# Kernel optimization log

Measured on AMD Instinct MI355X. Metric: run time of the kernel, lower is better.

The kernel has to match this reference:

```python
import jax, jax.numpy as jnp
from jax import lax
import numpy as np

D_MODEL = 1024
BATCH = 4
SEQ = 4096
DEPTH = 4
DEC_BATCH = 8
DEC_SEQ = 32

CHUNK = 64
NORM_EPS = 1e-6
GLA_HEADS = 4
GLA_DK = D_MODEL // 2
GLA_DV = D_MODEL
GLA_HK = GLA_DK // GLA_HEADS
GLA_HV = GLA_DV // GLA_HEADS
GLA_RANK = 16
GLA_TAU = 16.0
LRU_WIDTH = D_MODEL
LRU_BLOCKS = 8
LRU_BS = LRU_WIDTH // LRU_BLOCKS
CONV_WIDTH = 4
LRU_C = 8.0
RWKV_WIDTH = D_MODEL
RWKV_HD = 64
RWKV_HEADS = RWKV_WIDTH // RWKV_HD
DECAY_RANK = 64
AAA_RANK = 64
RWKV_GN_EPS = 64e-5
SHIFT_WIDTH = 3 * RWKV_WIDTH + DECAY_RANK + AAA_RANK
N_BRANCH = 3
SPLITS = (GLA_DK, GLA_DK, GLA_DV, GLA_RANK, GLA_DV, LRU_WIDTH, LRU_WIDTH, SHIFT_WIDTH, RWKV_WIDTH, N_BRANCH * D_MODEL)
SPLIT_IDX = tuple(int(s) for s in np.cumsum(SPLITS)[:-1])
D_IN = int(sum(SPLITS))
RWKV_SPLIT_IDX = (RWKV_WIDTH, 2 * RWKV_WIDTH, 3 * RWKV_WIDTH, 3 * RWKV_WIDTH + DECAY_RANK)


def rmsnorm(x, g):
    xf = x.astype(jnp.float32)
    y = xf * lax.rsqrt(jnp.mean(xf * xf, axis=-1, keepdims=True) + NORM_EPS)
    return (y * g.astype(jnp.float32)).astype(x.dtype)


def gla_branch(q, k, v, gd, w_gup, b_g, norm_g, s0):
    f32 = jnp.float32
    B, L, _ = q.shape
    log_a = jax.nn.log_sigmoid(gd.astype(f32) @ w_gup.astype(f32) + b_g.astype(f32)) / GLA_TAU
    c = CHUNK if L % CHUNK == 0 else L
    n = L // c

    def to_blocks(t, hd):
        return t.astype(f32).reshape(B, n, c, GLA_HEADS, hd).transpose(1, 0, 3, 2, 4)

    qb = to_blocks(q, GLA_HK) * (GLA_HK ** -0.5)
    kb = to_blocks(k, GLA_HK)
    vb = to_blocks(v, GLA_HV)
    ab = to_blocks(log_a, GLA_HK)
    causal = jnp.tril(jnp.ones((c, c), dtype=bool))[:, :, None]

    def step(S, blk):
        qc, kc, vc, ac = blk
        b = jnp.cumsum(ac, axis=2)
        diff = b[:, :, :, None, :] - b[:, :, None, :, :]
        decay = jnp.exp(jnp.where(causal, diff, -jnp.inf))
        scores = jnp.einsum('bhid,bhjd,bhijd->bhij', qc, kc, decay)
        o = (jnp.einsum('bhid,bhde->bhie', qc * jnp.exp(b), S)
             + jnp.einsum('bhij,bhje->bhie', scores, vc))
        b_end = b[:, :, -1:, :]
        S = (S * jnp.exp(b_end)[:, :, 0, :, None]
             + jnp.einsum('bhjd,bhje->bhde', kc * jnp.exp(b_end - b), vc))
        return S, o

    S, o = lax.scan(step, s0.astype(f32), (qb, kb, vb, ab))
    o = o.transpose(1, 0, 3, 2, 4).reshape(B, L, GLA_HEADS, GLA_HV)
    o = o * lax.rsqrt(jnp.mean(o * o, axis=-1, keepdims=True) + NORM_EPS)
    o = o * norm_g.astype(f32).reshape(GLA_HEADS, GLA_HV)
    return o.reshape(B, L, GLA_DV), S


def rglru_branch(xb, conv_w, conv_b, w_a, b_a, w_x, b_x, lam, conv0, h0):
    f32 = jnp.float32
    B, L, W = xb.shape
    xp = jnp.concatenate([conv0.astype(f32), xb.astype(f32)], axis=1)
    cw = conv_w.astype(f32)
    xc = sum(xp[:, t:t + L] * cw[t] for t in range(CONV_WIDTH)) + conv_b.astype(f32)
    new_conv = xp[:, L:]
    xblk = xc.reshape(B, L, LRU_BLOCKS, LRU_BS)
    r = jax.nn.sigmoid(jnp.einsum('blni,nij->blnj', xblk, w_a.astype(f32)).reshape(B, L, W) + b_a.astype(f32))
    i = jax.nn.sigmoid(jnp.einsum('blni,nij->blnj', xblk, w_x.astype(f32)).reshape(B, L, W) + b_x.astype(f32))
    log_a = -LRU_C * r * jax.nn.softplus(-lam.astype(f32))
    a = jnp.exp(log_a)
    u = jnp.sqrt(-jnp.expm1(2.0 * log_a)) * (i * xc)

    def comb(lft, rgt):
        a1, b1 = lft
        a2, b2 = rgt
        return a1 * a2, a2 * b1 + b2

    a_cum, h = lax.associative_scan(comb, (a, u), axis=1)
    h = h + a_cum * h0.astype(f32)[:, None, :]
    return h, new_conv, h[:, -1]


def rwkv7_branch(proj, shift0, mu, w0, w_up, a0, a_up, k_k, k_a, r_k, gn_w, gn_b, s0):
    f32 = jnp.float32
    B, L, _ = proj.shape
    pf = proj.astype(f32)
    prev = jnp.concatenate([shift0.astype(f32)[:, None, :], pf[:, :-1]], axis=1)
    xs = pf + (prev - pf) * mu.astype(f32)
    new_shift = proj[:, -1]
    r, k, v, wd, ad = jnp.split(xs, RWKV_SPLIT_IDX, axis=-1)
    w = w0.astype(f32) + jnp.tanh(wd) @ w_up.astype(f32)
    log_w = -jnp.exp(-jax.nn.softplus(-w) - 0.5)
    a = jax.nn.sigmoid(a0.astype(f32) + ad @ a_up.astype(f32))
    heads = lambda t: t.reshape(B, L, RWKV_HEADS, RWKV_HD)
    kk = heads(k * k_k.astype(f32))
    kk = kk * lax.rsqrt(jnp.sum(kk * kk, axis=-1, keepdims=True) + 1e-12)
    k = k * (1.0 + (a - 1.0) * k_a.astype(f32))
    rh, kh, vh, ah, wh = heads(r), heads(k), heads(v), heads(a), heads(jnp.exp(log_w))
    seq = (jnp.moveaxis(rh, 1, 0), jnp.moveaxis(wh, 1, 0), jnp.moveaxis(kh, 1, 0),
           jnp.moveaxis(vh, 1, 0), jnp.moveaxis(kk, 1, 0), jnp.moveaxis(ah, 1, 0))

    def step(S, inp):
        r_t, w_t, k_t, v_t, kk_t, a_t = inp
        sk = jnp.einsum('bhvk,bhk->bhv', S, kk_t)
        S = (S * w_t[:, :, None, :] - sk[..., None] * (kk_t * a_t)[:, :, None, :]
             + v_t[..., None] * k_t[:, :, None, :])
        return S, jnp.einsum('bhvk,bhk->bhv', S, r_t)

    S, y = lax.scan(step, s0.astype(f32), seq)
    y = jnp.moveaxis(y, 0, 1)
    mean = jnp.mean(y, axis=-1, keepdims=True)
    var = jnp.mean(jnp.square(y - mean), axis=-1, keepdims=True)
    y = ((y - mean) * lax.rsqrt(var + RWKV_GN_EPS) * gn_w.astype(f32).reshape(RWKV_HEADS, RWKV_HD)
         + gn_b.astype(f32).reshape(RWKV_HEADS, RWKV_HD))
    y = y + jnp.sum(rh * kh * r_k.astype(f32), axis=-1, keepdims=True) * vh
    return y.reshape(B, L, RWKV_WIDTH), new_shift, S


def run_trunk(x, gla0, lru_h0, lru_conv0, rwkv0, shift0, P):
    f32 = jnp.float32
    dt = x.dtype
    n_gla, n_h, n_conv, n_rw, n_shift = [], [], [], [], []
    for l in range(DEPTH):
        xn = rmsnorm(x, P['norm_g'][l])
        (q, k, v, gd, z_gla, xl, z_lru, rw, z_rw, gate_logits) = jnp.split(
            xn @ P['w_in'][l], SPLIT_IDX, axis=-1)
        o_gla, s_gla = gla_branch(q, k, v, gd, P['gla_w_gup'][l], P['gla_b_g'][l],
                                  P['gla_norm_g'][l], gla0[l])
        o_lru, conv_new, h_new = rglru_branch(xl, P['lru_conv_w'][l], P['lru_conv_b'][l],
                                              P['lru_w_a'][l], P['lru_b_a'][l], P['lru_w_x'][l],
                                              P['lru_b_x'][l], P['lru_lambda'][l],
                                              lru_conv0[l], lru_h0[l])
        o_rw, shift_new, s_rw = rwkv7_branch(rw, shift0[l], P['rwkv_mu'][l], P['rwkv_w0'][l],
                                             P['rwkv_w_up'][l], P['rwkv_a0'][l], P['rwkv_a_up'][l],
                                             P['rwkv_k_k'][l], P['rwkv_k_a'][l], P['rwkv_r_k'][l],
                                             P['rwkv_gn_w'][l], P['rwkv_gn_b'][l], rwkv0[l])
        g_a, g_b, g_c = jnp.split(jax.nn.sigmoid(gate_logits.astype(f32)), N_BRANCH, axis=-1)
        merged = (g_a * ((o_gla * jax.nn.silu(z_gla.astype(f32))) @ P['w_proj_gla'][l].astype(f32))
                  + g_b * ((o_lru * jax.nn.silu(z_lru.astype(f32))) @ P['w_proj_lru'][l].astype(f32))
                  + g_c * ((o_rw * jax.nn.silu(z_rw.astype(f32))) @ P['w_proj_rwkv'][l].astype(f32)))
        x = x + merged.astype(dt) @ P['w_out'][l]
        n_gla.append(s_gla.astype(dt))
        n_h.append(h_new.astype(dt))
        n_conv.append(conv_new.astype(dt))
        n_rw.append(s_rw.astype(dt))
        n_shift.append(shift_new.astype(dt))
    y = rmsnorm(x, P['final_norm_g'])
    return y, jnp.stack(n_gla), jnp.stack(n_h), jnp.stack(n_conv), jnp.stack(n_rw), jnp.stack(n_shift)


def setup_inputs(seed: int = 0) -> dict:
    key = jax.random.key(seed)
    ks = iter(jax.random.split(key, 48))
    f32 = jnp.float32

    def nrm(shape, s):
        return jax.random.normal(next(ks), shape, f32) * s

    def unif(shape, lo, hi):
        return jax.random.uniform(next(ks), shape, f32, lo, hi)

    x_prompt = nrm((BATCH, SEQ, D_MODEL), 1.0)
    x_sample = nrm((DEC_BATCH, DEC_SEQ, D_MODEL), 1.0)
    state_gla = nrm((DEPTH, DEC_BATCH, GLA_HEADS, GLA_HK, GLA_HV), 0.1)
    state_lru_h = nrm((DEPTH, DEC_BATCH, LRU_WIDTH), 0.5)
    state_lru_conv = nrm((DEPTH, DEC_BATCH, CONV_WIDTH - 1, LRU_WIDTH), 1.0)
    state_rwkv = nrm((DEPTH, DEC_BATCH, RWKV_HEADS, RWKV_HD, RWKV_HD), 0.1)
    state_rwkv_shift = nrm((DEPTH, DEC_BATCH, SHIFT_WIDTH), 1.0)
    norm_g = 1.0 + nrm((DEPTH, D_MODEL), 0.02)
    w_in = nrm((DEPTH, D_MODEL, D_IN), D_MODEL ** -0.5)
    gla_w_gup = nrm((DEPTH, GLA_RANK, GLA_DK), GLA_RANK ** -0.5)
    gla_b_g = 1.0 + nrm((DEPTH, GLA_DK), 0.1)
    gla_norm_g = 1.0 + nrm((DEPTH, GLA_DV), 0.02)
    lru_conv_w = nrm((DEPTH, CONV_WIDTH, LRU_WIDTH), CONV_WIDTH ** -0.5)
    lru_conv_b = nrm((DEPTH, LRU_WIDTH), 0.01)
    lru_w_a = nrm((DEPTH, LRU_BLOCKS, LRU_BS, LRU_BS), LRU_BS ** -0.5)
    lru_b_a = nrm((DEPTH, LRU_WIDTH), 0.01)
    lru_w_x = nrm((DEPTH, LRU_BLOCKS, LRU_BS, LRU_BS), LRU_BS ** -0.5)
    lru_b_x = nrm((DEPTH, LRU_WIDTH), 0.01)
    s = unif((DEPTH, LRU_WIDTH), 0.9, 0.999) ** (1.0 / LRU_C)
    lru_lambda = jnp.log(s) - jnp.log1p(-s)
    rwkv_mu = unif((DEPTH, SHIFT_WIDTH), 0.0, 1.0)
    rwkv_w0 = unif((DEPTH, RWKV_WIDTH), -6.0, -1.0)
    rwkv_w_up = nrm((DEPTH, DECAY_RANK, RWKV_WIDTH), 0.1 * DECAY_RANK ** -0.5)
    rwkv_a0 = nrm((DEPTH, RWKV_WIDTH), 0.1)
    rwkv_a_up = nrm((DEPTH, AAA_RANK, RWKV_WIDTH), AAA_RANK ** -0.5)
    rwkv_k_k = 0.85 + nrm((DEPTH, RWKV_WIDTH), 0.02)
# ... rest of the reference not shown
```

## Files before the change

kernel.hip:

```cpp
#include <hip/hip_runtime.h>
#include <hip/hip_cooperative_groups.h>
#include <cstdio>
namespace cg = cooperative_groups;

typedef unsigned short u16;
typedef __attribute__((ext_vector_type(8))) short bf16x8;
typedef __attribute__((ext_vector_type(4))) float f32x4;

#ifndef PROBE_DUP
#define PROBE_DUP 0
#endif
#ifndef MULTI_LAUNCH
#define MULTI_LAUNCH 0
#endif

constexpr int NTOK = 16640;
constexpr int NPT = 16384;
constexpr int DM = 1024;
constexpr int DIN = 12432;
constexpr int LDY = 6400;
constexpr int YQ = 0, YK = 512, YV = 1024, YGD = 2048, YXL = 2176, YRW = 3200;
constexpr int NMT = 130;
constexpr int NGJOB = 1056;

constexpr long O_YP = 0, O_YS = 16777216, O_GLAP = 17039360, O_LHP = 19136512, O_LCP = 19152896,
               O_RWP = 19202048, O_RSP = 20250624, O_GLAS = 20301824, O_LHS = 24496128, O_LCS = 24528896,
               O_RWS = 24627200, O_RSS = 26724352;

constexpr size_t al256(size_t x) { return (x + 255) & ~(size_t)255; }
constexpr size_t WS_X = 4096;
constexpr size_t WS_XN = al256(WS_X + (size_t)NTOK * DM * 4);
constexpr size_t WS_Y = al256(WS_XN + (size_t)NTOK * DM * 2);
constexpr size_t WS_WTIN = al256(WS_Y + (size_t)NTOK * LDY * 2 + 65536);
constexpr size_t WS_WTP = al256(WS_WTIN + (size_t)12544 * 1024 * 2);
constexpr size_t WS_WTLRU = al256(WS_WTP + (size_t)16 * 1024 * 1024 * 2);
constexpr size_t WS_WTRW = al256(WS_WTLRU + (size_t)4 * 2 * 8 * 16384 * 2);
constexpr size_t WS_OG = al256(WS_WTRW + (size_t)4 * 2 * 65536 * 2);
constexpr size_t WS_OL = al256(WS_OG + (size_t)NTOK * DM * 2);
constexpr size_t WS_OR = al256(WS_OL + (size_t)NTOK * DM * 2);
constexpr size_t WS_XC = al256(WS_OR + (size_t)NTOK * DM * 2);
constexpr size_t WS_GST = al256(WS_XC + (size_t)NTOK * DM * 2);
constexpr size_t WS_GDEC = al256(WS_GST + (size_t)NGJOB * 32768 * 2);
constexpr size_t WS_LLA = al256(WS_GDEC + (size_t)NGJOB * 128 * 4);
constexpr size_t WS_LVV = al256(WS_LLA + (size_t)NTOK * DM * 2);
constexpr size_t WS_LCH = al256(WS_LVV + (size_t)NTOK * DM * 2);
constexpr size_t WS_RWW = al256(WS_LCH + (size_t)256 * 1024 * 2 * 4);
constexpr size_t WS_RWA = al256(WS_RWW + (size_t)NTOK * DM * 4);
constexpr size_t WS_RT = al256(WS_RWA + (size_t)NTOK * DM * 2);
constexpr size_t WS_CSP = al256(WS_RT + (size_t)NTOK * 128 * 2);
constexpr size_t WS_CTL = al256(WS_CSP + 4096 * 4);
constexpr int CTL_CLAIM = 0;
constexpr int CTL_QP = 8 * 4096;
constexpr int CTL_QS = CTL_QP + 8;
constexpr int CTL_QG = CTL_QS + 8;
constexpr int CTL_ROLE = CTL_QG + 64;
constexpr int CTL_NCU = CTL_ROLE + 8 * 4096;
constexpr int CTL_WORDS = CTL_NCU + 8;
constexpr size_t WS_BAR = al256(WS_CTL + (size_t)CTL_WORDS * 4);
constexpr int HB_WORDS = 64 * 50;
constexpr size_t WS_END = al256(WS_BAR + (size_t)HB_WORDS * 4);

struct Params {
  const float* in[34];
  float* out;
  unsigned char* ws;
  int ph0, ph1;
};

struct Ctx { int tid, bid, nb; unsigned char* ws; float* out; };
#define TID (cx.tid)
#define BID (cx.bid)
#define NBLK (cx.nb)
extern __shared__ __attribute__((aligned(16))) unsigned char smem[];
constexpr int SMEM_CTL = 72 * 1024;
constexpr int SMEM_BYTES = SMEM_CTL + 64;

__device__ __forceinline__ u16 f2bf(float f) {
  unsigned u = __float_as_uint(f);
  u += 0x7fffu + ((u >> 16) & 1u);
  return (u16)(u >> 16);
}
__device__ __forceinline__ float bf2f(u16 h) { return __uint_as_float(((unsigned)h) << 16); }
__device__ __forceinline__ float sigmoidf_(float x) { return 1.f / (1.f + __expf(-x)); }
__device__ __forceinline__ float siluf_(float x) { return x / (1.f + __expf(-x)); }
__device__ __forceinline__ float logsigmoidf_(float x) { return fminf(x, 0.f) - __logf(1.f + __expf(-fabsf(x))); }

__device__ __forceinline__ float dppf(float x, const int ctrl) {
  return x;
}
#define DPP_ADD(x, ctrl) x += __int_as_float(__builtin_amdgcn_update_dpp(0, __float_as_int(x), ctrl, 0xF, 0xF, true))
__device__ __forceinline__ float row16_allsum(float x) {
  DPP_ADD(x, 0xB1);
  DPP_ADD(x, 0x4E);
  DPP_ADD(x, 0x141);
  DPP_ADD(x, 0x140);
  return x;
}
__device__ __forceinline__ float wave_allsum(float x) {
#pragma unroll
  for (int o = 32; o >= 1; o >>= 1) x += __shfl_xor(x, o);
  return x;
}

__device__ __forceinline__ void gemm_mainloop(const Ctx& cx, f32x4 (&acc)[4][4], const u16* Ag, int lda, const u16* Bg, int ldb, int K) {
  const int tid = TID, wid = tid >> 6, lane = tid & 63, wr = wid >> 1, wc = wid & 1, fr = lane & 15, fq = lane >> 4;
  const int nk = K >> 6;
  const int lr0 = tid >> 3, lc = ((tid & 7) ^ ((tid >> 4) & 7)) * 8;
  const u16* ga = Ag + (long)lr0 * lda + lc;
  const u16* gb = Bg + (long)lr0 * ldb + lc;
  const int swz = (fr >> 1) & 7;
#define G_ISSUE(kt_, buf_)                                                                                                   \
  {                                                                                                                          \
    unsigned char* d_ = smem + (buf_) * 32768 + tid * 16;                                                                    \
    _Pragma("unroll") for (int i = 0; i < 4; ++i) {                                                                          \
      __builtin_amdgcn_global_load_lds((const unsigned*)(ga + (long)(i * 32) * lda + (kt_) * 64),                            \
                                       (__attribute__((address_space(3))) unsigned*)(d_ + i * 4096), 16, 0, 0);              \
      __builtin_amdgcn_global_load_lds((const unsigned*)(gb + (long)(i * 32) * ldb + (kt_) * 64),                            \
                                       (__attribute__((address_space(3))) unsigned*)(d_ + 16384 + i * 4096), 16, 0, 0);      \
    }                                                                                                                        \
  }
  G_ISSUE(0, 0)
  asm volatile("s_waitcnt vmcnt(0)" ::: "memory");
  __syncthreads();
  for (int kt = 0; kt < nk; ++kt) {
    if (kt + 1 < nk) G_ISSUE(kt + 1, (kt + 1) & 1)
    const unsigned char* SA = smem + (kt & 1) * 32768;
    const unsigned char* SB = SA + 16384;
#pragma unroll
    for (int ks = 0; ks < 2; ++ks) {
      const int co = ((ks * 4 + fq) ^ swz) * 16;
      bf16x8 At[4], Bt[4];
#pragma unroll
      for (int m = 0; m < 4; ++m) At[m] = *(const bf16x8*)(SA + (wr * 64 + m * 16 + fr) * 128 + co);
#pragma unroll
      for (int n = 0; n < 4; ++n) Bt[n] = *(const bf16x8*)(SB + (wc * 64 + n * 16 + fr) * 128 + co);
#pragma unroll
      for (int m = 0; m < 4; ++m)
#pragma unroll
        for (int n = 0; n < 4; ++n) acc[m][n] = __builtin_amdgcn_mfma_f32_16x16x32_bf16(Bt[n], At[m], acc[m][n], 0, 0, 0);
    }
    asm volatile("s_waitcnt vmcnt(0)" ::: "memory");
    __syncthreads();
  }
#undef G_ISSUE
}
__device__ __forceinline__ void gemm_mainloop3(const Ctx& cx, f32x4 (&acc)[5][4], const u16* Ag, int lda, const u16* Bg, int ldb, int K) {
  const int tid = TID, wid = tid >> 6, lane = tid & 63, wr = wid >> 1, wc = wid & 1, fr = lane & 15, fq = lane >> 4;
  const int nk = K >> 6;
  const int lr0 = tid >> 3, lc = ((tid & 7) ^ ((tid >> 4) & 7)) * 8;
  const u16* ga = Ag + (long)lr0 * lda + lc;
  const u16* gb = Bg + (long)lr0 * ldb + lc;
  const int swz = (fr >> 1) & 7;
#define G3_ISSUE(kt_, buf_)                                                                                                  \
  {                                                                                                                          \
    unsigned char* d_ = smem + (buf_) * 36864 + tid * 16;                                                                    \
    _Pragma("unroll") for (int i = 0; i < 5; ++i)                                                                            \
      __builtin_amdgcn_global_load_lds((const unsigned*)(ga + (long)(i * 32) * lda + (kt_) * 64),                            \
                                       (__attribute__((address_space(3))) unsigned*)(d_ + i * 4096), 16, 0, 0);              \
    _Pragma("unroll") for (int i = 0; i < 4; ++i)                                                                            \
      __builtin_amdgcn_global_load_lds((const unsigned*)(gb + (long)(i * 32) * ldb + (kt_) * 64),                            \
                                       (__attribute__((address_space(3))) unsigned*)(d_ + 20480 + i * 4096), 16, 0, 0);      \
  }
  G3_ISSUE(0, 0)
  asm volatile("s_waitcnt vmcnt(0)" ::: "memory");
  __syncthreads();
  for (int kt = 0; kt < nk; ++kt) {
    if (kt + 1 < nk) G3_ISSUE(kt + 1, (kt + 1) & 1)
    const unsigned char* SA = smem + (kt & 1) * 36864;
    const unsigned char* SB = SA + 20480;
#pragma unroll
    for (int ks = 0; ks < 2; ++ks) {
      const int co = ((ks * 4 + fq) ^ swz) * 16;
      bf16x8 At[5], Bt[4];
#pragma unroll
      for (int m = 0; m < 5; ++m) At[m] = *(const bf16x8*)(SA + (wr * 80 + m * 16 + fr) * 128 + co);
#pragma unroll
      for (int n = 0; n < 4; ++n) Bt[n] = *(const bf16x8*)(SB + (wc * 64 + n * 16 + fr) * 128 + co);
#pragma unroll
      for (int m = 0; m < 5; ++m)
#pragma unroll
        for (int n = 0; n < 4; ++n) acc[m][n] = __builtin_amdgcn_mfma_f32_16x16x32_bf16(Bt[n], At[m], acc[m][n], 0, 0, 0);
    }
    asm volatile("s_waitcnt vmcnt(0)" ::: "memory");
    __syncthreads();
  }
#undef G3_ISSUE
}
__device__ __forceinline__ void acc_zero5(f32x4 (&acc)[5][4]) {
#pragma unroll
  for (int m = 0; m < 5; ++m)
#pragma unroll
    for (int n = 0; n < 4; ++n) acc[m][n] = (f32x4){0.f, 0.f, 0.f, 0.f};
}
#define EPI5_BEGIN                                                                                          \
  {                                                                                                         \
    int e_z = 0; asm volatile("" : "+v"(e_z));                                                              \
    const int e_tid = TID + e_z, e_wid = e_tid >> 6, e_lane = e_tid & 63, e_wr = e_wid >> 1, e_wc = e_wid & 1, \
              e_fr = e_lane & 15, e_fq = e_lane >> 4;                                                       \
    _Pragma("unroll") for (int m = 0; m < 5; ++m) { __builtin_amdgcn_sched_barrier(0);                      \
      _Pragma("unroll") for (int n = 0; n < 4; ++n) {                                                       \
      const int lrow = e_wr * 80 + m * 16 + e_fr;                                                           \
      const int lcol = e_wc * 64 + n * 16 + e_fq * 4;                                                       \
      const f32x4 v = acc[m][n];
#define EPI5_END \
  }              \
  }              \
  }
constexpr int NMT3 = 104;
__device__ __forceinline__ void acc_zero(f32x4 (&acc)[4][4]) {
#pragma unroll
  for (int m = 0; m < 4; ++m)
#pragma unroll
    for (int n = 0; n < 4; ++n) acc[m][n] = (f32x4){0.f, 0.f, 0.f, 0.f};
}
#define EPI4_BEGIN                                                                                          \
  {                                                                                                         \
    int e_z = 0; asm volatile("" : "+v"(e_z));                                                              \
    const int e_tid = TID + e_z, e_wid = e_tid >> 6, e_lane = e_tid & 63, e_wr = e_wid >> 1, e_wc = e_wid & 1, \
              e_fr = e_lane & 15, e_fq = e_lane >> 4;                                                       \
    _Pragma("unroll") for (int m = 0; m < 4; ++m) { __builtin_amdgcn_sched_barrier(0);                      \
      _Pragma("unroll") for (int n = 0; n < 4; ++n) {                                                       \
      const int lrow = e_wr * 64 + m * 16 + e_fr;                                                           \
      const int lcol = e_wc * 64 + n * 16 + e_fq * 4;                                                       \
      const f32x4 v = acc[m][n];
#define EPI4_END \
  }              \
  }              \
  }
__device__ __forceinline__ ushort4 pack4(float a, float b, float c, float d) {
  ushort4 o; o.x = f2bf(a); o.y = f2bf(b); o.z = f2bf(c); o.w = f2bf(d); return o;
}

__device__ __forceinline__ void tok_decode(int tok, int& seq, int& pos, int& L) {
  if (tok < NPT) { seq = tok >> 12; pos = tok & 4095; L = 4096; }
  else { int t = tok - NPT; seq = 4 + (t >> 5); pos = t & 31; L = 32; }
}

__device__ __forceinline__ void tconv_block(const float* __restrict__ src, long ldsrc, int n_src, int k8, u16* __restrict__ dst, int n_dst, long lddst) {
  float4 r[8];
#pragma unroll
  for (int j = 0; j < 8; ++j) r[j] = (n_src >= 0) ? *(const float4*)(src + (long)(k8 * 8 + j) * ldsrc + n_src) : make_float4(0.f, 0.f, 0.f, 0.f);
  bf16x8 v0, v1, v2, v3;
#pragma unroll
  for (int j = 0; j < 8; ++j) { v0[j] = (short)f2bf(r[j].x); v1[j] = (short)f2bf(r[j].y); v2[j] = (short)f2bf(r[j].z); v3[j] = (short)f2bf(r[j].w); }
  *(bf16x8*)(dst + (long)(n_dst + 0) * lddst + k8 * 8) = v0;
  *(bf16x8*)(dst + (long)(n_dst + 1) * lddst + k8 * 8) = v1;
  *(bf16x8*)(dst + (long)(n_dst + 2) * lddst + k8 * 8) = v2;
  *(bf16x8*)(dst + (long)(n_dst + 3) * lddst + k8 * 8) = v3;
}
__device__ __forceinline__ void tconv(const Ctx& cx, const float* __restrict__ src, int K, int N, u16* __restrict__ dst) {
  const int ng = N >> 2, items = ng * (K >> 3);
  for (int it = BID * 256 + TID; it < items; it += NBLK * 256) {
    const int g = it % ng, k8 = it / ng;
    tconv_block(src, N, g * 4, k8, dst, g * 4, K);
  }
}

__device__ __forceinline__ void phase_convw(const Ctx& cx, const Params& p) {
  u16* WTP = (u16*)(cx.ws + WS_WTP);
  u16* WTLRU = (u16*)(cx.ws + WS_WTLRU);
  u16* WTRW = (u16*)(cx.ws + WS_WTRW);
  for (int it = BID * 256 + TID; it < CTL_WORDS; it += NBLK * 256) ((int*)(cx.ws + WS_CTL))[it] = 0;
  for (int it = BID * 256 + TID; it < HB_WORDS; it += NBLK * 256) ((unsigned*)(cx.ws + WS_BAR))[it] = 0u;
  for (int it = BID * 256 + TID; it < 4096; it += NBLK * 256) {
    const float nl = -p.in[18][it];
    ((float*)(cx.ws + WS_CSP))[it] = -8.f * (fmaxf(nl, 0.f) + log1pf(__expf(-fabsf(nl))));
  }
  for (int l = 0; l < 4; ++l) {
    tconv(cx, p.in[29] + (long)l * 1048576, 1024, 1024, WTP + (long)(l * 4 + 0) * 1048576);
    tconv(cx, p.in[30] + (long)l * 1048576, 1024, 1024, WTP + (long)(l * 4 + 1) * 1048576);
    tconv(cx, p.in[31] + (long)l * 1048576, 1024, 1024, WTP + (long)(l * 4 + 2) * 1048576);
    tconv(cx, p.in[32] + (long)l * 1048576, 1024, 1024, WTP + (long)(l * 4 + 3) * 1048576);
    for (int n = 0; n < 8; ++n) {
      tconv(cx, p.in[14] + (long)(l * 8 + n) * 16384, 128, 128, WTLRU + (long)((l * 2 + 0) * 8 + n) * 16384);
      tconv(cx, p.in[16] + (long)(l * 8 + n) * 16384, 128, 128, WTLRU + (long)((l * 2 + 1) * 8 + n) * 16384);
    }
    tconv(cx, p.in[21] + (long)l * 65536, 64, 1024, WTRW + (long)(l * 2 + 0) * 65536);
    tconv(cx, p.in[23] + (long)l * 65536, 64, 1024, WTRW + (long)(l * 2 + 1) * 65536);
  }
}

__device__ __forceinline__ void phase_norm(const Ctx& cx, const Params& p, int l) {
  float* X = (float*)(cx.ws + WS_X);
  u16* XN = (u16*)(cx.ws + WS_XN);
  const int lane = TID & 63;
  const float* g = (l < 4) ? (p.in[7] + l * 1024) : p.in[33];
  for (int row = BID * 4 + (TID >> 6); row < NTOK; row += NBLK * 4) {
    const float* src = (l == 0) ? (row < NPT ? p.in[0] + (long)row * 1024 : p.in[1] + (long)(row - NPT) * 1024) : X + (long)row * 1024;
    float4 v[4];
    float ss = 0.f;
#pragma unroll
    for (int i = 0; i < 4; ++i) {
      v[i] = ((const float4*)src)[lane + 64 * i];
      ss += v[i].x * v[i].x + v[i].y * v[i].y + v[i].z * v[i].z + v[i].w * v[i].w;
    }
    ss = wave_allsum(ss);
    const float r = rsqrtf(ss * (1.f / 1024.f) + 1e-6f);
#pragma unroll
    for (int i = 0; i < 4; ++i) {
      const int c = (lane + 64 * i) * 4;
      float4 gg = *(const float4*)(g + c);
      float4 o;
      o.x = v[i].x * r * gg.x; o.y = v[i].y * r * gg.y; o.z = v[i].z * r * gg.z; o.w = v[i].w * r * gg.w;
      if (l == 0) ((float4*)(X + (long)row * 1024))[lane + 64 * i] = v[i];
      if (l < 4) {
        ushort4 ob;
        ob.x = f2bf(o.x); ob.y = f2bf(o.y); ob.z = f2bf(o.z); ob.w = f2bf(o.w);
        *(ushort4*)(XN + (long)row * 1024 + c) = ob;
      } else {
        float* dst = (row < NPT) ? (cx.out + O_YP + (long)row * 1024) : (cx.out + O_YS + (long)(row - NPT) * 1024);
        *(float4*)(dst + c) = o;
      }
    }
  }
  if (l < 4) {
    const float* W = p.in[8] + (long)l * 1024 * DIN;
    u16* WT = (u16*)(cx.ws + WS_WTIN);
    const int items = (12544 / 4) * 128;
    for (int it = BID * 256 + TID; it < items; it += NBLK * 256) {
      const int g = it % 3136, k8 = it / 3136, n = g * 4;
      int sc;
      if (n < 6400) {
        if (n < 2064) sc = n;
        else if (n < 2176) sc = -1;
        else if (n < 3200) sc = 3088 + (n - 2176);
        else sc = 5136 + (n - 3200);
      } else {
        const int q = n - 6400;
        if (q < 1024) sc = 2064 + q;
        else if (q < 2048) sc = 4112 + (q - 1024);
        else if (q < 3072) sc = 8336 + (q - 2048);
        else sc = 9360 + (q - 3072);
      }
      tconv_block(W, DIN, sc, k8, WT, n, 1024);
    }
  }
}

#define TILE_LOOP_BEGIN(NT_)                                                                \
  {                                                                                         \
    const int tl_total = NMT * (NT_), tl_per = NBLK >> 3, tl_x = BID & 7, tl_l = BID >> 3;  \
    const int tl_full = (NT_) >> 3;                                                         \
    for (int tl_it = 0;; ++tl_it) {                                                         \
      const int tl_base = (tl_it * 8 + tl_x) * tl_per;                                      \
      if (tl_it * 8 * tl_per >= tl_total) break;                                            \
      const int t = tl_base + tl_l;                                                         \
      if (t >= tl_total) continue;                                                          \
      int mt, nt;                                                                           \
      if (t < tl_full * (NMT * 8)) { const int sn = t / (NMT * 8), r = t % (NMT * 8); mt = r >> 3; nt = sn * 8 + (r & 7); } \
      else { const int r = t - tl_full * (NMT * 8), wn = (NT_) - tl_full * 8; mt = r / wn; nt = tl_full * 8 + r % wn; }
#define TILE3_LOOP_BEGIN(NT_)                                                                \
  {                                                                                         \
    const int tl_total = NMT3 * (NT_), tl_per = NBLK >> 3, tl_x = BID & 7, tl_l = BID >> 3;  \
    const int tl_full = (NT_) >> 3;                                                         \
    for (int tl_it = 0;; ++tl_it) {                                                         \
      const int tl_base = (tl_it * 8 + tl_x) * tl_per;                                      \
      if (tl_it * 8 * tl_per >= tl_total) break;                                            \
      const int t = tl_base + tl_l;                                                         \
      if (t >= tl_total) continue;                                                          \
      int mt, nt;                                                                           \
      if (t < tl_full * (NMT3 * 8)) { const int sn = t / (NMT3 * 8), r = t % (NMT3 * 8); mt = r >> 3; nt = sn * 8 + (r & 7); } \
      else { const int r = t - tl_full * (NMT3 * 8), wn = (NT_) - tl_full * 8; mt = r / wn; nt = tl_full * 8 + r % wn; }
#define TILE_LOOP_END \
    }                 \
  }

__device__ __forceinline__ void phase_inproj1(const Ctx& cx, const Params& p) {
  const u16* XN = (const u16*)(cx.ws + WS_XN);
  const u16* WT = (const u16*)(cx.ws + WS_WTIN);
  u16* Y = (u16*)(cx.ws + WS_Y);
  TILE_LOOP_BEGIN(50)
    f32x4 acc[4][4];
    acc_zero(acc);
    gemm_mainloop(cx, acc, XN + (long)mt * 128 * 1024, 1024, WT + (long)nt * 128 * 1024, 1024, 1024);
    EPI4_BEGIN
      *(ushort4*)(Y + (long)(mt * 128 + lrow) * LDY + nt * 128 + lcol) = pack4(v[0], v[1], v[2], v[3]);
    EPI4_END
  TILE_LOOP_END
}

__device__ __forceinline__ void phase_prep(const Ctx& cx, const Params& p, int l) {
  const u16* __restrict__ Y = (const u16*)(cx.ws + WS_Y);
  u16* __restrict__ XC = (u16*)(cx.ws + WS_XC);
  u16* __restrict__ RT = (u16*)(cx.ws + WS_RT);
  const int gtid = BID * 256 + TID, gstr = NBLK * 256;
  const float* cw = p.in[12] + l * 4096;
  const float* cb = p.in[13] + l * 1024;
#pragma unroll 2
  for (int it = gtid; it < NTOK * 128; it += gstr) {
    const int tok = it >> 7, c = (it & 127) * 8;
    int seq, pos, L;
    tok_decode(tok, seq, pos, L);
    float a[8], cur[8];
    {
      const float4 b0 = *(const float4*)(cb + c), b1 = *(const float4*)(cb + c + 4);
      a[0] = b0.x; a[1] = b0.y; a[2] = b0.z; a[3] = b0.w; a[4] = b1.x; a[5] = b1.y; a[6] = b1.z; a[7] = b1.w;
    }
#pragma unroll
    for (int t = 0; t < 4; ++t) {
      const int pp = pos - 3 + t;
      float x[8];
      if (pp >= 0) {
        const bf16x8 xv = *(const bf16x8*)(Y + (long)(tok - 3 + t) * LDY + YXL + c);
#pragma unroll
        for (int j = 0; j < 8; ++j) x[j] = bf2f((u16)xv[j]);
      } else if (seq >= 4) {
        const float* s_ = p.in[4] + ((long)((l * 8 + (seq - 4)) * 3 + (pos + t))) * 1024 + c;
#pragma unroll
        for (int j = 0; j < 8; ++j) x[j] = s_[j];
      } else {
#pragma unroll
        for (int j = 0; j < 8; ++j) x[j] = 0.f;
      }
      const float4 w0 = *(const float4*)(cw + t * 1024 + c), w1 = *(const float4*)(cw + t * 1024 + c + 4);
      a[0] += w0.x * x[0]; a[1] += w0.y * x[1]; a[2] += w0.z * x[2]; a[3] += w0.w * x[3];
      a[4] += w1.x * x[4]; a[5] += w1.y * x[5]; a[6] += w1.z * x[6]; a[7] += w1.w * x[7];
      if (t == 3) {
#pragma unroll
        for (int j = 0; j < 8; ++j) cur[j] = x[j];
      }
    }
    bf16x8 o;
#pragma unroll
    for (int j = 0; j < 8; ++j) o[j] = (short)f2bf(a[j]);
    *(bf16x8*)(XC + (long)tok * 1024 + c) = o;
    if (pos >= L - 3) {
      const int jj = pos - (L - 3);
      float* dst = (seq < 4) ? (cx.out + O_LCP + ((long)((l * 4 + seq) * 3 + jj)) * 1024 + c)
                             : (cx.out + O_LCS + ((long)((l * 8 + (seq - 4)) * 3 + jj)) * 1024 + c);
      *(float4*)dst = make_float4(cur[0], cur[1], cur[2], cur[3]);
      *(float4*)(dst + 4) = make_float4(cur[4], cur[5], cur[6], cur[7]);
    }
  }
  const float* mu = p.in[19] + l * 3200;
#pragma unroll 4
  for (int it = gtid; it < NTOK * 128; it += gstr) {
    const int tok = it >> 7, c = it & 127;
    int seq, pos, L;
    tok_decode(tok, seq, pos, L);
    const float cur = bf2f(Y[(long)tok * LDY + YRW + 3072 + c]);
    float prev;
    if (pos > 0) prev = bf2f(Y[(long)(tok - 1) * LDY + YRW + 3072 + c]);
    else if (seq >= 4) prev = p.in[6][(long)(l * 8 + (seq - 4)) * 3200 + 3072 + c];
    else prev = 0.f;
    const float xs = cur + (prev - cur) * mu[3072 + c];
    RT[(long)tok * 128 + c] = f2bf(c < 64 ? tanhf(xs) : xs);
  }
  for (int it = gtid; it < 12 * 3200; it += gstr) {
    const int seq = it / 3200, c = it % 3200;
    const int last = (seq < 4) ? (seq * 4096 + 4095) : (NPT + (seq - 4) * 32 + 31);
    const float v = bf2f(Y[(long)last * LDY + YRW + c]);
    if (seq < 4) cx.out[O_RSP + (long)(l * 4 + seq) * 3200 + c] = v;
    else cx.out[O_RSS + (long)(l * 8 + (seq - 4)) * 3200 + c] = v;
  }
}

__device__ __forceinline__ void gla_job_decode(int job, int& seq, int& h, int& tok0, int& valid) {
  if (job < 1024) { seq = job >> 8; int rem = job & 255; h = rem & 3; tok0 = seq * 4096 + (rem >> 2) * 64; valid = 64; }
  else { int j = job - 1024; seq = 4 + (j >> 2); h = j & 3; tok0 = NPT + (seq - 4) * 32; valid = 32; }
}
constexpr int G_SGD = 0;
constexpr int G_SHT = 4096;
constexpr int G_SSS = 5120;
constexpr int G_QD = 6144;
constexpr int G_KN = G_QD + 17408;
constexpr int G_P = G_KN + 17408;
constexpr int GS = 136, PS = 72;

#define GLA_LA(i_, valid_)                                                                       \
  ({                                                                                             \
    float x_ = g_bg;                                                                             \
    _Pragma("unroll") for (int r4 = 0; r4 < 4; ++r4) {                                           \
      const float4 gv = *(const float4*)(sGD + (i_) * 16 + r4 * 4);                              \
      x_ += gv.x * g_wg[r4 * 4] + gv.y * g_wg[r4 * 4 + 1] + gv.z * g_wg[r4 * 4 + 2] + gv.w * g_wg[r4 * 4 + 3]; \
    }                                                                                            \
    float la_ = logsigmoidf_(x_) * (1.f / 16.f);                                                 \
    if ((i_) >= (valid_)) la_ = 0.f;                                                             \
    la_;                                                                                         \
  })
#define GLA_CUMSUM(l_, h_, tok0_, valid_)                                                                          \
  const int g_tid = TID, g_d = g_tid & 127, g_half = g_tid >> 7;                                                    \
  float* sGD = (float*)(smem + G_SGD);                                                                              \
  float* sHT = (float*)(smem + G_SHT);                                                                              \
  {                                                                                                                 \
    _Pragma("unroll") for (int q = 0; q < 4; ++q) {                                                                 \
      const int idx = g_tid * 4 + q, i = idx >> 4, r = idx & 15;                                                    \
      const int ti = (i < valid_) ? i : (valid_ - 1);                                                               \
      sGD[idx] = bf2f(Y[(long)(tok0_ + ti) * LDY + YGD + r]);                                                       \
    }                                                                                                               \
  }                                                                                                                 \
  float g_wg[16];                                                                                                   \
  _Pragma("unroll") for (int r = 0; r < 16; ++r) g_wg[r] = p.in[9][(long)(l_ * 16 + r) * 512 + h_ * 128 + g_d];      \
  const float g_bg = p.in[10][l_ * 512 + h_ * 128 + g_d];                                                           \
  __syncthreads();                                                                                                  \
  {                                                                                                                 \
    float run = 0.f;                                                                                                \
    _Pragma("unroll 2") for (int ii = 0; ii < 32; ++ii) run += GLA_LA(g_half * 32 + ii, valid_);                    \
    sHT[g_half * 128 + g_d] = run;                                                                                  \
  }                                                                                                                 \
  __syncthreads();                                                                                                  \
  const float g_off = g_half ? sHT[g_d] : 0.f;                                                                      \
  const float g_bend = sHT[g_d] + sHT[128 + g_d];

__device__ __forceinline__ void gla_phase_a(const Ctx& cx, const Params& p, int l, int job) {
  const u16* Y = (const u16*)(cx.ws + WS_Y);
  u16* GST = (u16*)(cx.ws + WS_GST);
  float* GDEC = (float*)(cx.ws + WS_GDEC);
  int seq, h, tok0, valid;
  gla_job_decode(job, seq, h, tok0, valid);
  __syncthreads();
  GLA_CUMSUM(l, h, tok0, valid)
  u16* sKd = (u16*)(smem + G_QD);
  {
    float run = g_off;
#pragma unroll 4
    for (int ii = 0; ii < 32; ++ii) {
      const int i = g_half * 32 + ii;
      run += GLA_LA(i, valid);
      float kv = 0.f;
      if (i < valid) kv = bf2f(Y[(long)(tok0 + i) * LDY + YK + h * 128 + g_d]);
      sKd[i * GS + g_d] = f2bf(kv * __expf(g_bend - run));
    }
  }
  if (g_half == 0) GDEC[job * 128 + g_d] = __expf(g_bend);
  __syncthreads();
  const int wid = g_tid >> 6, lane = g_tid & 63, fr = lane & 15, fq = lane >> 4;
  bf16x8 Af[4][2];
#pragma unroll
  for (int mt = 0; mt < 4; ++mt)
#pragma unroll
    for (int ks = 0; ks < 2; ++ks)
#pragma unroll
      for (int jj = 0; jj < 8; ++jj) {
        int jrow = ks * 32 + fq * 8 + jj;
        jrow = jrow < valid ? jrow : valid - 1;
        Af[mt][ks][jj] = (short)Y[(long)(tok0 + jrow) * LDY + YV + h * 256 + wid * 64 + mt * 16 + fr];
      }
#pragma unroll 1
  for (int nt = 0; nt < 8; ++nt) {
    bf16x8 Bf[2];
#pragma unroll
    for (int ks = 0; ks < 2; ++ks)
#pragma unroll
      for (int jj = 0; jj < 8; ++jj) Bf[ks][jj] = (short)sKd[(ks * 32 + fq * 8 + jj) * GS + nt * 16 + fr];
    f32x4 acc[4];
#pragma unroll
    for (int mt = 0; mt < 4; ++mt) {
      acc[mt] = (f32x4){0.f, 0.f, 0.f, 0.f};
#pragma unroll
      for (int ks = 0; ks < 2; ++ks) acc[mt] = __builtin_amdgcn_mfma_f32_16x16x32_bf16(Af[mt][ks], Bf[ks], acc[mt], 0, 0, 0);
    }
#pragma unroll
    for (int mt = 0; mt < 4; ++mt)
#pragma unroll
      for (int jj = 0; jj < 4; ++jj) {
        const int er = wid * 64 + mt * 16 + fq * 4 + jj;
        GST[(long)job * 32768 + er * 128 + nt * 16 + fr] = f2bf(acc[mt][jj]);
      }
  }
}

__device__ __forceinline__ void gla_phase_c(const Ctx& cx, const Params& p, int l, int job) {
  const u16* Y = (const u16*)(cx.ws + WS_Y);
  const u16* GST = (const u16*)(cx.ws + WS_GST);
  u16* OG = (u16*)(cx.ws + WS_OG);
  int seq, h, tok0, valid;
  gla_job_decode(job, seq, h, tok0, valid);
  __syncthreads();
  GLA_CUMSUM(l, h, tok0, valid)
  (void)g_bend;
  u16* sQd = (u16*)(smem + G_QD);
  u16* sKn = (u16*)(smem + G_KN);
  u16* sP = (u16*)(smem + G_P);
  float* sSS = (float*)(smem + G_SSS);
  {
    float run = g_off;
#pragma unroll 4
    for (int ii = 0; ii < 32; ++ii) {
      const int i = g_half * 32 + ii;
      run += GLA_LA(i, valid);
      float qv = 0.f, kv = 0.f;
      if (i < valid) {
        qv = bf2f(Y[(long)(tok0 + i) * LDY + YQ + h * 128 + g_d]);
        kv = bf2f(Y[(long)(tok0 + i) * LDY + YK + h * 128 + g_d]);
      }
      sQd[i * GS + g_d] = f2bf(qv * __expf(run) * 0.08838834764831845f);
      sKn[i * GS + g_d] = f2bf(kv * __expf(-run));
    }
  }
  __syncthreads();
  const int wid = g_tid >> 6, lane = g_tid & 63, fr = lane & 15, fq = lane >> 4;
  {
    f32x4 sc[4];
#pragma unroll
    for (int jt = 0; jt < 4; ++jt) sc[jt] = (f32x4){0.f, 0.f, 0.f, 0.f};
#pragma unroll
    for (int ks = 0; ks < 4; ++ks) {
      bf16x8 a = *(const bf16x8*)(sQd + (wid * 16 + fr) * GS + ks * 32 + fq * 8);
#pragma unroll
      for (int jt = 0; jt < 4; ++jt) {
        bf16x8 b = *(const bf16x8*)(sKn + (jt * 16 + fr) * GS + ks * 32 + fq * 8);
        sc[jt] = __builtin_amdgcn_mfma_f32_16x16x32_bf16(a, b, sc[jt], 0, 0, 0);
      }
    }
#pragma unroll
    for (int jt = 0; jt < 4; ++jt)
#pragma unroll
      for (int jj = 0; jj < 4; ++jj) {
        const int i = wid * 16 + fq * 4 + jj, j = jt * 16 + fr;
        sP[i * PS + j] = f2bf(j <= i ? sc[jt][jj] : 0.f);
      }
  }
  __syncthreads();
  f32x4 acc[4][4];
  acc_zero(acc);
#pragma unroll 1
  for (int ks = 0; ks < 4; ++ks) {
    bf16x8 a[4];
#pragma unroll
    for (int mt = 0; mt < 4; ++mt) a[mt] = *(const bf16x8*)(sQd + (mt * 16 + fr) * GS + ks * 32 + fq * 8);
#pragma unroll
    for (int nt = 0; nt < 4; ++nt) {
      const bf16x8 b = *(const bf16x8*)(GST + (long)job * 32768 + (wid * 64 + nt * 16 + fr) * 128 + ks * 32 + fq * 8);
#pragma unroll
      for (int mt = 0; mt < 4; ++mt) acc[mt][nt] = __builtin_amdgcn_mfma_f32_16x16x32_bf16(a[mt], b, acc[mt][nt], 0, 0, 0);
    }
  }
#pragma unroll 1
  for (int ks = 0; ks < 2; ++ks) {
    bf16x8 a[4];
#pragma unroll
    for (int mt = 0; mt < 4; ++mt) a[mt] = *(const bf16x8*)(sP + (mt * 16 + fr) * PS + ks * 32 + fq * 8);
#pragma unroll
    for (int nt = 0; nt < 4; ++nt) {
      bf16x8 b;
#pragma unroll
      for (int jj = 0; jj < 8; ++jj) {
// ... 808 lines not shown
```

Baseline: 8.527 ms.

## Raise wave priority around MFMA blocks and revert transposes to scalar loads

Wraps the MFMA inner loops of both GEMM mainloops in s_setprio(1)/s_setprio(0), so waves issuing matrix instructions get scheduling priority over waves doing loads. It also replaces the 4-column float4 weight transpose/convert helper with a per-column scalar version that does strided single-float loads. That brings back the older, less vectorized transpose path, which issues four times as many items with non-vectorized global reads. The transpose runs once per call for the weights and once per layer for the input projection.

```diff
diff --git a/kernel.hip b/kernel.hip
--- a/kernel.hip
+++ b/kernel.hip
@@ -134,10 +134,12 @@
       for (int m = 0; m < 4; ++m) At[m] = *(const bf16x8*)(SA + (wr * 64 + m * 16 + fr) * 128 + co);
 #pragma unroll
       for (int n = 0; n < 4; ++n) Bt[n] = *(const bf16x8*)(SB + (wc * 64 + n * 16 + fr) * 128 + co);
+      __builtin_amdgcn_s_setprio(1);
 #pragma unroll
       for (int m = 0; m < 4; ++m)
 #pragma unroll
         for (int n = 0; n < 4; ++n) acc[m][n] = __builtin_amdgcn_mfma_f32_16x16x32_bf16(Bt[n], At[m], acc[m][n], 0, 0, 0);
+      __builtin_amdgcn_s_setprio(0);
     }
     asm volatile("s_waitcnt vmcnt(0)" ::: "memory");
     __syncthreads();
@@ -176,10 +178,12 @@
       for (int m = 0; m < 5; ++m) At[m] = *(const bf16x8*)(SA + (wr * 80 + m * 16 + fr) * 128 + co);
 #pragma unroll
       for (int n = 0; n < 4; ++n) Bt[n] = *(const bf16x8*)(SB + (wc * 64 + n * 16 + fr) * 128 + co);
+      __builtin_amdgcn_s_setprio(1);
 #pragma unroll
       for (int m = 0; m < 5; ++m)
 #pragma unroll
         for (int n = 0; n < 4; ++n) acc[m][n] = __builtin_amdgcn_mfma_f32_16x16x32_bf16(Bt[n], At[m], acc[m][n], 0, 0, 0);
+      __builtin_amdgcn_s_setprio(0);
     }
     asm volatile("s_waitcnt vmcnt(0)" ::: "memory");
     __syncthreads();
@@ -236,23 +240,14 @@
   else { int t = tok - NPT; seq = 4 + (t >> 5); pos = t & 31; L = 32; }
 }
 
-__device__ __forceinline__ void tconv_block(const float* __restrict__ src, long ldsrc, int n_src, int k8, u16* __restrict__ dst, int n_dst, long lddst) {
-  float4 r[8];
-#pragma unroll
-  for (int j = 0; j < 8; ++j) r[j] = (n_src >= 0) ? *(const float4*)(src + (long)(k8 * 8 + j) * ldsrc + n_src) : make_float4(0.f, 0.f, 0.f, 0.f);
-  bf16x8 v0, v1, v2, v3;
-#pragma unroll
-  for (int j = 0; j < 8; ++j) { v0[j] = (short)f2bf(r[j].x); v1[j] = (short)f2bf(r[j].y); v2[j] = (short)f2bf(r[j].z); v3[j] = (short)f2bf(r[j].w); }
-  *(bf16x8*)(dst + (long)(n_dst + 0) * lddst + k8 * 8) = v0;
-  *(bf16x8*)(dst + (long)(n_dst + 1) * lddst + k8 * 8) = v1;
-  *(bf16x8*)(dst + (long)(n_dst + 2) * lddst + k8 * 8) = v2;
-  *(bf16x8*)(dst + (long)(n_dst + 3) * lddst + k8 * 8) = v3;
-}
 __device__ __forceinline__ void tconv(const Ctx& cx, const float* __restrict__ src, int K, int N, u16* __restrict__ dst) {
-  const int ng = N >> 2, items = ng * (K >> 3);
+  const int items = N * (K >> 3);
   for (int it = BID * 256 + TID; it < items; it += NBLK * 256) {
-    const int g = it % ng, k8 = it / ng;
-    tconv_block(src, N, g * 4, k8, dst, g * 4, K);
+    int n = it % N, k8 = it / N;
+    bf16x8 v;
+#pragma unroll
+    for (int j = 0; j < 8; ++j) v[j] = (short)f2bf(src[(long)(k8 * 8 + j) * N + n]);
+    *(bf16x8*)(dst + (long)n * K + k8 * 8) = v;
   }
 }
 
@@ -316,9 +311,9 @@
   if (l < 4) {
     const float* W = p.in[8] + (long)l * 1024 * DIN;
     u16* WT = (u16*)(cx.ws + WS_WTIN);
-    const int items = (12544 / 4) * 128;
+    const int items = 12544 * 128;
     for (int it = BID * 256 + TID; it < items; it += NBLK * 256) {
-      const int g = it % 3136, k8 = it / 3136, n = g * 4;
+      int n = it % 12544, k8 = it / 12544;
       int sc;
       if (n < 6400) {
         if (n < 2064) sc = n;
@@ -326,13 +321,16 @@
         else if (n < 3200) sc = 3088 + (n - 2176);
         else sc = 5136 + (n - 3200);
       } else {
-        const int q = n - 6400;
+        int q = n - 6400;
         if (q < 1024) sc = 2064 + q;
         else if (q < 2048) sc = 4112 + (q - 1024);
         else if (q < 3072) sc = 8336 + (q - 2048);
         else sc = 9360 + (q - 3072);
       }
-      tconv_block(W, DIN, sc, k8, WT, n, 1024);
+      bf16x8 v;
+#pragma unroll
+      for (int j = 0; j < 8; ++j) v[j] = (sc >= 0) ? (short)f2bf(W[(long)(k8 * 8 + j) * DIN + sc]) : (short)0;
+      *(bf16x8*)(WT + (long)n * 1024 + k8 * 8) = v;
     }
   }
 }
```

After: 8.501 ms. Within noise of the previous version (-0.3%).
